# Kernel optimization log

Measured on AMD Instinct MI355X. Metric: run time of the kernel, lower is better.

Reference implementation:

```python
import jax, jax.numpy as jnp
from jax import lax

D_MODEL = 1024
BATCH = 16
SEQ = 256
DEPTH = 2
DEC_BATCH = 4
DEC_SEQ = 2048
PAST_LEN = 256

GRID_W = 64
N_EVEN = (DEPTH + 1) // 2
N_ODD = DEPTH // 2
HEAD_DIM = 64
N_HEADS = 8
N_KV_HEADS = 2
GROUP = N_HEADS // N_KV_HEADS
ATT_WIDTH = N_HEADS * HEAD_DIM
KV_WIDTH = N_KV_HEADS * HEAD_DIM
WINDOW = 128
BLK = 128
ROPE_BASE = 10000.0
CONV_CH = 512
CONV_K = 31
IN_EVEN = ATT_WIDTH + 2 * KV_WIDTH + 2 * CONV_CH
MIX_EVEN = ATT_WIDTH + CONV_CH
LRU_WIDTH = 1024
LRU_BLOCKS = 8
LRU_BW = LRU_WIDTH // LRU_BLOCKS
LRU_CONV_K = 4
LRU_C = 8.0
D_FF = 4 * D_MODEL
EPS = 1e-6
NEG_INF = -1e30


def _rmsnorm(x, g):
    xf = x.astype(jnp.float32)
    y = xf * lax.rsqrt(jnp.mean(xf * xf, axis=-1, keepdims=True) + EPS)
    return (y * g.astype(jnp.float32)).astype(x.dtype)


def _layernorm(x, g, b):
    xf = x.astype(jnp.float32)
    mu = jnp.mean(xf, axis=-1, keepdims=True)
    var = jnp.mean(jnp.square(xf - mu), axis=-1, keepdims=True)
    y = (xf - mu) * lax.rsqrt(var + EPS)
    return (y * g.astype(jnp.float32) + b.astype(jnp.float32)).astype(x.dtype)


def _adaln(cond, w_mod, b_mod):
    return jnp.split(jax.nn.silu(cond) @ w_mod + b_mod, 6, axis=-1)


def _modulate(x, g, shift, scale):
    return _rmsnorm(x, g) * (1 + scale) + shift


def _sq_relu_mlp(h, w1, w2):
    return jnp.square(jax.nn.relu(h @ w1)) @ w2


def _dwconv(x, w, b, pad_l, pad_r):
    y = lax.conv_general_dilated(
        x, w[:, None, :].astype(x.dtype), window_strides=(1,),
        padding=[(pad_l, pad_r)], dimension_numbers=('NWC', 'WIO', 'NWC'),
        feature_group_count=x.shape[-1])
    return y + b


def _rope_axis(x, pos):
    n = x.shape[-1] // 2
    inv = ROPE_BASE ** (-jnp.arange(n, dtype=jnp.float32) / n)
    ang = pos.astype(jnp.float32)[:, None] * inv[None, :]
    cos = jnp.cos(ang)[:, None, :]
    sin = jnp.sin(ang)[:, None, :]
    x1, x2 = x[..., :n], x[..., n:]
    return jnp.concatenate([x1 * cos - x2 * sin, x2 * cos + x1 * sin], axis=-1)


def _axial_rope(x):
    T = x.shape[1]
    rows = T // GRID_W
    row = jnp.repeat(jnp.arange(rows), GRID_W)
    col = jnp.tile(jnp.arange(GRID_W), rows)
    xf = x.astype(jnp.float32)
    h = HEAD_DIM // 2
    out = jnp.concatenate([_rope_axis(xf[..., :h], row), _rope_axis(xf[..., h:], col)], axis=-1)
    return out.astype(x.dtype)


def _attend(q, k, v, mask, sink):
    B, Q = q.shape[0], q.shape[1]
    s = jnp.einsum('bqkgd,bskd->bkgqs', q, k).astype(jnp.float32) * (HEAD_DIM ** -0.5)
    if mask is not None:
        s = jnp.where(mask, s, NEG_INF)
    sink_col = jnp.broadcast_to(sink.astype(jnp.float32)[None, :, :, None, None],
                                (B, N_KV_HEADS, GROUP, Q, 1))
    p = jax.nn.softmax(jnp.concatenate([s, sink_col], axis=-1), axis=-1)[..., :-1]
    return jnp.einsum('bkgqs,bskd->bqkgd', p.astype(v.dtype), v)


def _context_attention(q, k, v, sink):
    B, C = q.shape[0], q.shape[1]
    nq = C // BLK
    qb = q.reshape(B, nq, BLK, N_KV_HEADS, GROUP, HEAD_DIM).transpose(1, 0, 2, 3, 4, 5)
    o = lax.map(lambda qi: _attend(qi, k, v, None, sink), qb)
    return o.transpose(1, 0, 2, 3, 4, 5).reshape(B, C, ATT_WIDTH)


def _latent_attention(q, k, v, ck, cv, sink):
    B, T = q.shape[0], q.shape[1]
    nb = T // BLK
    C = ck.shape[1]
    qb = q.reshape(B, nb, BLK, N_KV_HEADS, GROUP, HEAD_DIM).transpose(1, 0, 2, 3, 4, 5)
    kp = jnp.pad(k, ((0, 0), (BLK, BLK), (0, 0), (0, 0)))
    vp = jnp.pad(v, ((0, 0), (BLK, BLK), (0, 0), (0, 0)))
    a_idx = jnp.arange(BLK)[:, None]
    b_idx = jnp.arange(3 * BLK)[None, :]
    ctx_mask = jnp.ones((BLK, C), dtype=bool)

    def block(args):
        n, qi = args
        kw = lax.dynamic_slice_in_dim(kp, n * BLK, 3 * BLK, axis=1)
        vw = lax.dynamic_slice_in_dim(vp, n * BLK, 3 * BLK, axis=1)
        i = n * BLK + a_idx
        j = n * BLK - BLK + b_idx
        m = (jnp.abs(i - j) <= WINDOW) & (j >= 0) & (j < T)
        return _attend(qi, jnp.concatenate([kw, ck], axis=1), jnp.concatenate([vw, cv], axis=1),
                       jnp.concatenate([m, ctx_mask], axis=1), sink)

    o = lax.map(block, (jnp.arange(nb), qb))
    return o.transpose(1, 0, 2, 3, 4, 5).reshape(B, T, ATT_WIDTH)


def _conformer_conv(u, w, b, g, beta):
    a, gate = jnp.split(u, 2, axis=-1)
    z = _dwconv(a * jax.nn.sigmoid(gate), w, b, CONV_K // 2, CONV_K // 2)
    return jax.nn.silu(_layernorm(z, g, beta))


def _even_split(h, w_in):
    B, T = h.shape[0], h.shape[1]
    q, k, v, u = jnp.split(h @ w_in, [ATT_WIDTH, ATT_WIDTH + KV_WIDTH, ATT_WIDTH + 2 * KV_WIDTH], axis=-1)
    return (q.reshape(B, T, N_HEADS, HEAD_DIM), k.reshape(B, T, N_KV_HEADS, HEAD_DIM),
            v.reshape(B, T, N_KV_HEADS, HEAD_DIM), u)


def _even_ctx(h, w_in, w_out, sink, cw, cb, cg, cbeta):
    q, k, v, u = _even_split(h, w_in)
    o_att = _context_attention(q, k, v, sink.reshape(N_KV_HEADS, GROUP))
    o_conv = _conformer_conv(u, cw, cb, cg, cbeta)
    return jnp.concatenate([o_att, o_conv], axis=-1) @ w_out, k, v


def _even_lat(h, ck, cv, w_in, w_out, sink, cw, cb, cg, cbeta):
    q, k, v, u = _even_split(h, w_in)
    q = _axial_rope(q)
    k = _axial_rope(k)
    o_att = _latent_attention(q, k, v, ck, cv, sink.reshape(N_KV_HEADS, GROUP))
    o_conv = _conformer_conv(u, cw, cb, cg, cbeta)
    return jnp.concatenate([o_att, o_conv], axis=-1) @ w_out


def _lru_coeffs(xc, wa, ba, wx, bx, lam):
    B, T = xc.shape[0], xc.shape[1]
    xb = xc.reshape(B, T, LRU_BLOCKS, LRU_BW)
    r = jax.nn.sigmoid(jnp.einsum('btnc,ncd->btnd', xb, wa.astype(jnp.float32)).reshape(B, T, LRU_WIDTH)
                       + ba.astype(jnp.float32))
    i = jax.nn.sigmoid(jnp.einsum('btnc,ncd->btnd', xb, wx.astype(jnp.float32)).reshape(B, T, LRU_WIDTH)
                       + bx.astype(jnp.float32))
    log_a = -LRU_C * r * jax.nn.softplus(-lam.astype(jnp.float32))
    a = jnp.exp(log_a)
    return a, jnp.sqrt(-jnp.expm1(2.0 * log_a)) * (i * xc)


def _linear_scan(a, b, h0, reverse):
    idx = -1 if reverse else 0
    b = b.at[:, idx].add(a[:, idx] * h0)

    def comb(l, r):
        al, bl = l
        ar, br = r
        return al * ar, ar * bl + br

    _, h = lax.associative_scan(comb, (a, b), reverse=reverse, axis=1)
    return h


def _odd_core(h, h0, w_in, w_out, cw, cb, wa, ba, wx, bx, lam):
    gate_br, rec = jnp.split(h @ w_in, 2, axis=-1)
    xc = _dwconv(rec, cw, cb, 1, 2).astype(jnp.float32)
    a_f, b_f = _lru_coeffs(xc, wa[0], ba[0], wx[0], bx[0], lam[0])
    h_f = _linear_scan(a_f, b_f, h0[:, 0].astype(jnp.float32), False)
    a_b, b_b = _lru_coeffs(xc, wa[1], ba[1], wx[1], bx[1], lam[1])
    h_b = _linear_scan(a_b, b_b, h0[:, 1].astype(jnp.float32), True)
    y = (h_f + h_b).astype(h.dtype) * jax.nn.gelu(gate_br)
    return y @ w_out, h_f, h_b


def setup_inputs(seed: int = 0) -> dict:
    key = jax.random.key(seed)
    ks = jax.random.split(key, 32)

    def nrm(k, shape, scale):
        return jax.random.normal(k, shape, jnp.float32) * scale

    u = jax.random.uniform(ks[28], (N_ODD, 2, LRU_WIDTH), jnp.float32, minval=0.9, maxval=0.999)
    a_init = u ** (1.0 / LRU_C)
    return {
        "x_prompt": nrm(ks[0], (BATCH, SEQ, D_MODEL), 1.0),
        "x_sample": nrm(ks[1], (DEC_BATCH, DEC_SEQ, D_MODEL), 1.0),
        "c": nrm(ks[2], (DEC_BATCH, D_MODEL), 1.0),
        "cache_k": nrm(ks[3], (DEC_BATCH, N_EVEN, PAST_LEN, N_KV_HEADS, HEAD_DIM), 1.0),
        "cache_v": nrm(ks[4], (DEC_BATCH, N_EVEN, PAST_LEN, N_KV_HEADS, HEAD_DIM), 1.0),
        "state_lru": nrm(ks[5], (DEC_BATCH, N_ODD, 2, LRU_WIDTH), 0.5),
        "c_ctx": nrm(ks[6], (D_MODEL,), 1.0),
        "w_mod": nrm(ks[7], (DEPTH, D_MODEL, 6 * D_MODEL), D_MODEL ** -0.5),
        "b_mod": nrm(ks[8], (DEPTH, 6 * D_MODEL), 0.02),
        "norm_mix": 1.0 + nrm(ks[9], (DEPTH, D_MODEL), 0.1),
        "norm_ffn": 1.0 + nrm(ks[10], (DEPTH, D_MODEL), 0.1),
        "w_ff1": nrm(ks[11], (DEPTH, D_MODEL, D_FF), D_MODEL ** -0.5),
        "w_ff2": nrm(ks[12], (DEPTH, D_FF, D_MODEL), D_FF ** -0.5),
        "att_in": nrm(ks[13], (N_EVEN, D_MODEL, IN_EVEN), D_MODEL ** -0.5),
        "att_out": nrm(ks[14], (N_EVEN, MIX_EVEN, D_MODEL), MIX_EVEN ** -0.5),
        "att_sink": nrm(ks[15], (N_EVEN, N_HEADS), 0.5),
        "conv_w": nrm(ks[16], (N_EVEN, CONV_K, CONV_CH), CONV_K ** -0.5),
        "conv_b": nrm(ks[17], (N_EVEN, CONV_CH), 0.02),
        "conv_norm_g": 1.0 + nrm(ks[18], (N_EVEN, CONV_CH), 0.1),
        "conv_norm_b": nrm(ks[19], (N_EVEN, CONV_CH), 0.02),
        "lru_in": nrm(ks[20], (N_ODD, D_MODEL, 2 * LRU_WIDTH), D_MODEL ** -0.5),
        "lru_out": nrm(ks[21], (N_ODD, LRU_WIDTH, D_MODEL), LRU_WIDTH ** -0.5),
        "lru_conv_w": nrm(ks[22], (N_ODD, LRU_CONV_K, LRU_WIDTH), LRU_CONV_K ** -0.5),
        "lru_conv_b": nrm(ks[23], (N_ODD, LRU_WIDTH), 0.02),
        "lru_wa": nrm(ks[24], (N_ODD, 2, LRU_BLOCKS, LRU_BW, LRU_BW), LRU_BW ** -0.5),
        "lru_ba": nrm(ks[25], (N_ODD, 2, LRU_WIDTH), 0.02),
        "lru_wx": nrm(ks[26], (N_ODD, 2, LRU_BLOCKS, LRU_BW, LRU_BW), LRU_BW ** -0.5),
        "lru_bx": nrm(ks[27], (N_ODD, 2, LRU_WIDTH), 0.02),
        "lru_lam": jnp.log(a_init) - jnp.log1p(-a_init),
        "final_norm": 1.0 + nrm(ks[29], (D_MODEL,), 0.1),
    }


def reference(x_prompt, x_sample, c, cache_k, cache_v, state_lru, c_ctx,
              w_mod, b_mod, norm_mix, norm_ffn, w_ff1, w_ff2,
              att_in, att_out, att_sink, conv_w, conv_b, conv_norm_g, conv_norm_b,
              lru_in, lru_out, lru_conv_w, lru_conv_b, lru_wa, lru_ba, lru_wx, lru_bx, lru_lam,
              final_norm):
    y_p = x_prompt
    y_s = x_sample
    cond_ctx = c_ctx[None, None, :]
    cond_lat = c[:, None, :]
    new_k, new_v, new_h = [], [], []
    for li in range(DEPTH):
        mp = _adaln(cond_ctx, w_mod[li], b_mod[li])
        ms = _adaln(cond_lat, w_mod[li], b_mod[li])
        hp = _modulate(y_p, norm_mix[li], mp[0], mp[1])
        hs = _modulate(y_s, norm_mix[li], ms[0], ms[1])
        if li % 2 == 0:
            e = li // 2
            ep = (att_in[e], att_out[e], att_sink[e], conv_w[e], conv_b[e], conv_norm_g[e], conv_norm_b[e])
            op, kp, vp = _even_ctx(hp, *ep)
            new_k.append(kp)
            new_v.append(vp)
            os_ = _even_lat(hs, cache_k[:, e], cache_v[:, e], *ep)
# ... rest of the reference not shown
```

## Files before the change

kernel.hip:

```cpp
#include <hip/hip_runtime.h>
#include <hip/hip_cooperative_groups.h>
#include <cstdio>
#include <cstdint>
namespace cg = cooperative_groups;

#ifndef N_LAUNCH_MODE
#define N_LAUNCH_MODE 1
#endif

#define LAS __attribute__((address_space(3)))
typedef unsigned short bf16_t;
typedef short bf16x8 __attribute__((ext_vector_type(8)));
typedef float f32x4 __attribute__((ext_vector_type(4)));
typedef float f32x2 __attribute__((ext_vector_type(2)));
typedef unsigned u32x4 __attribute__((ext_vector_type(4)));
typedef unsigned u32x2 __attribute__((ext_vector_type(2)));

constexpr int MT = 12288, MCTX = 4096, DM = 1024;
constexpr int NPH = 19;
constexpr size_t MiB = 1024 * 1024;
constexpr size_t WS_MOD = 0;
constexpr size_t WS_SUM = 256 * 1024;
constexpr size_t WS_CK = WS_SUM + 3 * MiB;
constexpr size_t WS_CVT = WS_CK + 256 * 1024;
// ... 359 lines not shown
            float lu[4];
#pragma unroll
            for (int j = 0; j < 4; ++j) { const float e = __expf(-lm4[j]); lu[j] = -8.0f * e * (1.0f - e * (0.5f - e * (0.33333333f - e * 0.25f))); }
#pragma unroll
            for (int ai = 0; ai < 2; ++ai)
#pragma unroll
                for (int m = 0; m < 4; ++m) {
                    const int r = rbase + ai * 128 + m * 16;
                    const u32x2 xw = *(const u32x2*)(XC + (size_t)r * 1024 + chb);
                    const float xc[4] = {bflo(xw.x), bfhi(xw.x), bflo(xw.y), bfhi(xw.y)};
                    const f32x4 pr = acc[ai][0][m][n] + ba4, pi = acc[ai][1][m][n] + bx4;
                    u32x4 w;
#pragma unroll
                    for (int j = 0; j < 4; ++j) { const float rr = sigmoidf_(pr[j]), ii = sigmoidf_(pi[j]); const float la = rr * lu[j];
                        const float a2 = __expf(2.0f * la); const float bb = sqrtf(fmaxf(1.0f - a2, 0.f)) * ii * xc[j]; w[j] = cvt_pk_bf16(la, bb); }
                    *(u32x4*)(LB + ((size_t)dir * MT + r) * 1024 + chb) = w;
                    asm volatile("" ::: "memory");
                }
        }
    }
};

struct TJob { const float* src; bf16_t* dst; int K, N, ldd, kind; };
constexpr int N_ADA = 192, N_TR = 5696, N_CACHE = 32;

__device__ __forceinline__ void phase_prep(const Params& p, LAS unsigned char* lds) {
    const int tid = threadIdx.x;
    unsigned char* ws = p.ws;
    for (int it = blockIdx.x; it < N_ADA + N_TR + N_CACHE; it += gridDim.x) {
        if (it < N_ADA) {
            const int l = it / 96, n0 = (it % 96) * 64;
            LAS float* sc = (LAS float*)lds;
            LAS float* red = (LAS float*)(lds + 20480);
            for (int i = tid; i < 5120; i += 512) { const int j = i >> 10, k = i & 1023; const float x = (j == 0) ? p.in[6][k] : p.in[2][(j - 1) * 1024 + k]; sc[i] = x / (1.0f + __expf(-x)); }
            __syncthreads();
            const int col = tid & 63, kg = tid >> 6;
            const float* w = p.in[7] + (size_t)l * 1024 * 6144 + (size_t)(kg * 128) * 6144 + n0 + col;
            float a0 = 0.f, a1 = 0.f, a2 = 0.f, a3 = 0.f, a4 = 0.f;
#pragma unroll 8
            for (int k = 0; k < 128; ++k) { const float wv = w[(size_t)k * 6144]; const int kk = kg * 128 + k;
                a0 += sc[kk] * wv; a1 += sc[1024 + kk] * wv; a2 += sc[2048 + kk] * wv; a3 += sc[3072 + kk] * wv; a4 += sc[4096 + kk] * wv; }
            red[(kg * 5 + 0) * 64 + col] = a0; red[(kg * 5 + 1) * 64 + col] = a1; red[(kg * 5 + 2) * 64 + col] = a2; red[(kg * 5 + 3) * 64 + col] = a3; red[(kg * 5 + 4) * 64 + col] = a4;
            __syncthreads();
            if (tid < 320) { const int j = tid >> 6; float s = 0.f;
#pragma unroll
                for (int g = 0; g < 8; ++g) s += red[(g * 5 + j) * 64 + col];
                ((float*)(ws + WS_MOD))[(l * 5 + j) * 6144 + n0 + col] = s + p.in[8][l * 6144 + n0 + col]; }
            __syncthreads();
        } else if (it < N_ADA + N_TR) {
            int t = it - N_ADA; TJob j;
            if (t < 448) { j = {p.in[13], (bf16_t*)(ws + WS_WATTIN), 1024, 1792, 1024, 1}; }
            else if ((t -= 448) < 256) { j = {p.in[14], (bf16_t*)(ws + WS_WATTOUT), 1024, 1024, 1024, 0}; }
            else if ((t -= 256) < 2048) { const int l = t >> 10; t &= 1023; j = {p.in[11] + (size_t)l * 1024 * 4096, (bf16_t*)(ws + WS_WFF1) + (size_t)l * 4096 * 1024, 1024, 4096, 1024, 0}; }
            else if ((t -= 2048) < 2048) { const int l = t >> 10; t &= 1023; j = {p.in[12] + (size_t)l * 4096 * 1024, (bf16_t*)(ws + WS_WFF2) + (size_t)l * 1024 * 4096, 4096, 1024, 4096, 0}; }
            else if ((t -= 2048) < 512) { j = {p.in[20], (bf16_t*)(ws + WS_WLRUIN), 1024, 2048, 1024, 0}; }
            else if ((t -= 512) < 256) { j = {p.in[21], (bf16_t*)(ws + WS_WLRUOUT), 1024, 1024, 1024, 0}; }
            else { t -= 256; const int mtx = t >> 2; t &= 3; const int which = mtx >> 4, dir = (mtx >> 3) & 1, blk = mtx & 7;
                j = {(which ? p.in[26] : p.in[24]) + (size_t)(dir * 8 + blk) * 16384, (bf16_t*)(ws + WS_WG) + (size_t)(blk * 512 + dir * 256 + which * 128) * 128, 128, 128, 128, 0}; }
            const int nn = j.N >> 6, k0 = (t / nn) * 64, n0 = (t % nn) * 64;
            LAS bf16_t* tile = (LAS bf16_t*)lds;
#pragma unroll
            for (int ps = 0; ps < 2; ++ps) { const int kk = (tid >> 4) + 32 * ps, n4 = tid & 15;
                const f32x4 v = *(const f32x4*)(j.src + (size_t)(k0 + kk) * j.N + n0 + 4 * n4);
#pragma unroll
                for (int e = 0; e < 4; ++e) tile[(4 * n4 + e) * 72 + kk] = (bf16_t)(cvt_pk_bf16(v[e], 0.f) & 0xffffu); }
            __syncthreads();
            { const int nl = tid >> 3, k8 = tid & 7; int n = n0 + nl;
              if (j.kind == 1 && n >= 768) { const int np = n - 768, sel = np >> 9, chn = np & 511; n = 768 + (chn >> 7) * 256 + sel * 128 + (chn & 127); }
              const u32x4 v = *(const LAS u32x4*)(lds + nl * 144 + k8 * 16);
              *(u32x4*)(j.dst + (size_t)n * j.ldd + k0 + 8 * k8) = v; }
            __syncthreads();
        } else {
            const int ci = it - N_ADA - N_TR;
            bf16_t* cK = (bf16_t*)(ws + WS_CK); bf16_t* cVt = (bf16_t*)(ws + WS_CVT);
            for (int e = tid; e < 4096; e += 512) { const int o = ci * 4096 + e;
                { const int d = o & 63, t = (o >> 6) & 255, kvh = (o >> 14) & 1, b = o >> 15; cK[o] = (bf16_t)(cvt_pk_bf16(p.in[3][((size_t)(b * 256 + t) * 2 + kvh) * 64 + d], 0.f) & 0xffffu); }
                { const int t = o & 255, d = (o >> 8) & 63, kvh = (o >> 14) & 1, b = o >> 15; cVt[o] = (bf16_t)(cvt_pk_bf16(p.in[4][((size_t)(b * 256 + t) * 2 + kvh) * 64 + d], 0.f) & 0xffffu); } }
        }
    }
}

template <int MODE>
__device__ __forceinline__ void phase_norm(const Params& p, const float* gvec, const float* modl, int ch_shift, int ch_scale) {
    const int lane = threadIdx.x & 63, wid = threadIdx.x >> 6;
    bf16_t* HA = (bf16_t*)(p.ws + WS_HA);
    for (int row = blockIdx.x * 8 + wid; row < MT; row += gridDim.x * 8) {
        const float* src = (MODE == 0) ? (row < MCTX ? p.in[0] + (size_t)row * 1024 : p.in[1] + (size_t)(row - MCTX) * 1024) : p.out + (size_t)row * 1024;
        f32x4 v[4]; float ss = 0.f;
#pragma unroll
        for (int i = 0; i < 4; ++i) { v[i] = *(const f32x4*)(src + i * 256 + lane * 4); ss += v[i][0] * v[i][0] + v[i][1] * v[i][1] + v[i][2] * v[i][2] + v[i][3] * v[i][3]; }
#pragma unroll
        for (int o = 32; o >= 1; o >>= 1) ss += __shfl_xor(ss, o);
        const float rstd = rsqrtf(ss * (1.0f / 1024.0f) + 1e-6f);
        const int mi = row < MCTX ? 0 : 1 + ((row - MCTX) >> 11);
#pragma unroll
        for (int i = 0; i < 4; ++i) { const int c = i * 256 + lane * 4; const f32x4 g4 = *(const f32x4*)(gvec + c);
            f32x4 o = v[i] * rstd * g4;
            if (MODE < 2) { const f32x4 sc = *(const f32x4*)(modl + mi * 6144 + ch_scale * 1024 + c), sh = *(const f32x4*)(modl + mi * 6144 + ch_shift * 1024 + c);
                o = o * (sc + 1.0f) + sh;
                u32x2 w; w.x = cvt_pk_bf16(o[0], o[1]); w.y = cvt_pk_bf16(o[2], o[3]); *(u32x2*)(HA + (size_t)row * 1024 + c) = w; }
            else *(f32x4*)(p.out + (size_t)row * 1024 + c) = o; }
    }
}

constexpr int SV_OFF = 128 * 144;
__device__ __forceinline__ void attn_item(const Params& p, LAS unsigned char* lds, int it) {
    const int tid = threadIdx.x, lane = tid & 63, wid = tid >> 6, fr = lane & 15, fq = lane >> 4;
    unsigned char* ws = p.ws;
    const bf16_t* Q = (const bf16_t*)(ws + WS_Q); const bf16_t* Kb = (const bf16_t*)(ws + WS_KB);
    const bf16_t* VtL = (const bf16_t*)(ws + WS_VTL); const bf16_t* VtC = (const bf16_t*)(ws + WS_VTC);
    const bf16_t* cK = (const bf16_t*)(ws + WS_CK); const bf16_t* cVt = (const bf16_t*)(ws + WS_CVT);
    bf16_t* MIX = (bf16_t*)(ws + WS_MIX);
    const bool lat = it < 128;
    int b, kvh, n = 0, row0;
    if (lat) { b = it >> 5; kvh = (it >> 4) & 1; n = it & 15; row0 = MCTX + b * 2048 + n * 128; }
    else { const int i2 = it - 128; b = i2 >> 2; kvh = (i2 >> 1) & 1; row0 = b * 256 + (i2 & 1) * 128; }
    const int g = wid >> 1, qoff = (wid & 1) * 64, h = kvh * 4 + g;
    bf16x8 qreg[4][2];
#pragma unroll
    for (int qs = 0; qs < 4; ++qs)
#pragma unroll
        for (int dh = 0; dh < 2; ++dh) qreg[qs][dh] = *(const bf16x8*)(Q + (size_t)(row0 + qoff + qs * 16 + fr) * 512 + h * 64 + dh * 32 + fq * 8);
    const float sink = p.in[15][h];
    float m_[4], l_[4]; f32x4 o[4][4];
// ... 83 lines not shown
    __syncthreads();
    const f32x4 g0 = *(const f32x4*)(p.in[18] + lane * 8), g1 = *(const f32x4*)(p.in[18] + lane * 8 + 4), be0 = *(const f32x4*)(p.in[19] + lane * 8), be1 = *(const f32x4*)(p.in[19] + lane * 8 + 4);
#pragma unroll 1
    for (int q = 0; q < 4; ++q) { const int t = wid * 4 + q;
        const LAS float* zr = (const LAS float*)(lds + 65536 + t * 2048);
        f32x4 v0 = *(const LAS f32x4*)(zr + lane * 8), v1 = *(const LAS f32x4*)(zr + lane * 8 + 4);
        float s = (v0[0] + v0[1]) + (v0[2] + v0[3]) + (v1[0] + v1[1]) + (v1[2] + v1[3]);
#pragma unroll
        for (int o = 32; o >= 1; o >>= 1) s += __shfl_xor(s, o);
        const float mean = s * (1.0f / 512.0f);
        v0 = v0 - mean; v1 = v1 - mean;
        float qv = (v0[0] * v0[0] + v0[1] * v0[1]) + (v0[2] * v0[2] + v0[3] * v0[3]) + (v1[0] * v1[0] + v1[1] * v1[1]) + (v1[2] * v1[2] + v1[3] * v1[3]);
#pragma unroll
        for (int o = 32; o >= 1; o >>= 1) qv += __shfl_xor(qv, o);
        const float rstd = rsqrtf(qv * (1.0f / 512.0f) + 1e-6f);
        v0 = v0 * rstd * g0 + be0; v1 = v1 * rstd * g1 + be1;
#pragma unroll
        for (int j = 0; j < 4; ++j) { v0[j] = v0[j] * sigmoidf_(v0[j]); v1[j] = v1[j] * sigmoidf_(v1[j]); }
        u32x4 w; w.x = cvt_pk_bf16(v0[0], v0[1]); w.y = cvt_pk_bf16(v0[2], v0[3]); w.z = cvt_pk_bf16(v1[0], v1[1]); w.w = cvt_pk_bf16(v1[2], v1[3]);
        *(u32x4*)(MIX + (size_t)(row0 + t) * 1024 + 512 + lane * 8) = w; }
}

__device__ __forceinline__ void phase_conv4(const Params& p) {
    const bf16_t* R = (const bf16_t*)(p.ws + WS_R); bf16_t* XC = (bf16_t*)(p.ws + WS_HA);
    for (int idx = blockIdx.x * 512 + threadIdx.x; idx < MT * 128; idx += gridDim.x * 512) {
        const int row = idx >> 7, c8 = idx & 127;
        int s0, s1; if (row < MCTX) { s0 = row & ~255; s1 = s0 + 256; } else { s0 = MCTX + ((row - MCTX) & ~2047); s1 = s0 + 2048; }
        f32x4 a0 = *(const f32x4*)(p.in[23] + c8 * 8), a1 = *(const f32x4*)(p.in[23] + c8 * 8 + 4);
#pragma unroll
        for (int k = 0; k < 4; ++k) { const int rr = row + k - 1;
            if (rr >= s0 && rr < s1) { const u32x4 x = *(const u32x4*)(R + (size_t)rr * 1024 + c8 * 8);
                const f32x4 w0 = *(const f32x4*)(p.in[22] + k * 1024 + c8 * 8), w1 = *(const f32x4*)(p.in[22] + k * 1024 + c8 * 8 + 4);
                a0[0] += w0[0] * bflo(x.x); a0[1] += w0[1] * bfhi(x.x); a0[2] += w0[2] * bflo(x.y); a0[3] += w0[3] * bfhi(x.y);
                a1[0] += w1[0] * bflo(x.z); a1[1] += w1[1] * bfhi(x.z); a1[2] += w1[2] * bflo(x.w); a1[3] += w1[3] * bfhi(x.w); } }
        u32x4 w; w.x = cvt_pk_bf16(a0[0], a0[1]); w.y = cvt_pk_bf16(a0[2], a0[3]); w.z = cvt_pk_bf16(a1[0], a1[1]); w.w = cvt_pk_bf16(a1[2], a1[3]);
        *(u32x4*)(XC + (size_t)row * 1024 + c8 * 8) = w;
    }
}

constexpr int CH = 64, NCHUNK = MT / CH;
__device__ __forceinline__ void phase_scan_sum(const Params& p) {
    const unsigned* LB = (const unsigned*)(p.ws + WS_LB); float* SUM = (float*)(p.ws + WS_SUM);
    const int cp = threadIdx.x;
    for (int bi = blockIdx.x; bi < NCHUNK * 2; bi += gridDim.x) {
        const int c = bi >> 1, dir = bi & 1;
        const unsigned* base = LB + ((size_t)dir * MT + (size_t)c * CH) * 1024 + 2 * cp;
        float A0 = 1.f, A1 = 1.f, B0 = 0.f, B1 = 0.f;
#pragma unroll 8
        for (int i = 0; i < CH; ++i) { const int t = dir ? (CH - 1 - i) : i; const u32x2 w = *(const u32x2*)(base + (size_t)t * 1024);
            const float a0 = __expf(bflo(w.x)), a1 = __expf(bflo(w.y)); B0 = a0 * B0 + bfhi(w.x); B1 = a1 * B1 + bfhi(w.y); A0 *= a0; A1 *= a1; }
        *(f32x4*)(SUM + ((size_t)(c * 2 + dir) * 1024 + 2 * cp) * 2) = (f32x4){A0, B0, A1, B1};
    }
}

__device__ __forceinline__ void phase_scan_final(const Params& p) {
    unsigned* LB = (unsigned*)(p.ws + WS_LB); const float* SUM = (const float*)(p.ws + WS_SUM);
    const unsigned* G = (const unsigned*)(p.ws + WS_G); unsigned* YA = (unsigned*)(p.ws + WS_R);
    float* outh = p.out + 13631488;
    const int cp = threadIdx.x;
    for (int c = blockIdx.x; c < NCHUNK; c += gridDim.x) {
        const int row0 = c * CH; const bool ctx = row0 < MCTX;
        int cs0, ncs, b; if (ctx) { b = row0 >> 8; cs0 = b * 4; ncs = 4; } else { b = (row0 - MCTX) >> 11; cs0 = 64 + b * 32; ncs = 32; }
        float hf0 = 0.f, hf1 = 0.f, hb0 = 0.f, hb1 = 0.f;
        if (!ctx) { const f32x2 f = *(const f32x2*)(p.in[5] + (size_t)(b * 2 + 0) * 1024 + 2 * cp), bk = *(const f32x2*)(p.in[5] + (size_t)(b * 2 + 1) * 1024 + 2 * cp); hf0 = f.x; hf1 = f.y; hb0 = bk.x; hb1 = bk.y; }
        for (int cc = cs0; cc < c; ++cc) { const f32x4 s = *(const f32x4*)(SUM + ((size_t)(cc * 2 + 0) * 1024 + 2 * cp) * 2); hf0 = s[0] * hf0 + s[1]; hf1 = s[2] * hf1 + s[3]; }
        for (int cc = cs0 + ncs - 1; cc > c; --cc) { const f32x4 s = *(const f32x4*)(SUM + ((size_t)(cc * 2 + 1) * 1024 + 2 * cp) * 2); hb0 = s[0] * hb0 + s[1]; hb1 = s[2] * hb1 + s[3]; }
        unsigned* lf = LB + ((size_t)row0) * 1024 + 2 * cp;
        const unsigned* lb = LB + ((size_t)MT + row0) * 1024 + 2 * cp;
#pragma unroll 8
        for (int t = 0; t < CH; ++t) { const u32x2 w = *(const u32x2*)(lf + (size_t)t * 1024);
            hf0 = __expf(bflo(w.x)) * hf0 + bfhi(w.x); hf1 = __expf(bflo(w.y)) * hf1 + bfhi(w.y);
            *(f32x2*)(lf + (size_t)t * 1024) = (f32x2){hf0, hf1}; }
        if (ctx && c == cs0 + ncs - 1) *(f32x2*)(outh + (size_t)(b * 2 + 0) * 1024 + 2 * cp) = (f32x2){hf0, hf1};
#pragma unroll 8
        for (int t = CH - 1; t >= 0; --t) { const u32x2 w = *(const u32x2*)(lb + (size_t)t * 1024);
            hb0 = __expf(bflo(w.x)) * hb0 + bfhi(w.x); hb1 = __expf(bflo(w.y)) * hb1 + bfhi(w.y);
            const f32x2 hf = *(const f32x2*)(lf + (size_t)t * 1024); const unsigned gw = G[(size_t)(row0 + t) * 512 + cp];
            YA[(size_t)(row0 + t) * 512 + cp] = cvt_pk_bf16((hf.x + hb0) * bflo(gw), (hf.y + hb1) * bfhi(gw)); }
        if (ctx && c == cs0) *(f32x2*)(outh + (size_t)(b * 2 + 1) * 1024 + 2 * cp) = (f32x2){hb0, hb1};
    }
}

__global__ void __launch_bounds__(512, 2) mega(Params p) {
    extern __shared__ __attribute__((aligned(16))) unsigned char lds_raw[];
    LAS unsigned char* lds = (LAS unsigned char*)lds_raw;
    cg::grid_group grid = cg::this_grid();
    if (threadIdx.x == 0) { *(volatile LAS unsigned*)(lds + 131072) = 0u; *(volatile LAS unsigned*)(lds + 131076) = 0u; }
    __syncthreads();
    XcdBarrier xbar = xcd_barrier_post((unsigned*)(p.ws + WS_BAR), (volatile LAS unsigned*)(lds + 131072));
    if (p.ph_hi > NPH) grid.sync();
    unsigned char* ws = p.ws;
    const float* mod0 = (const float*)(ws + WS_MOD); const float* mod1 = mod0 + 5 * 6144;
    bf16_t* HA = (bf16_t*)(ws + WS_HA);
    const int G_ = gridDim.x, bx = blockIdx.x;
#ifndef REP_MASK
#define REP_MASK 0u
#endif
#define NREP(k) (1 + (int)((REP_MASK >> (k)) & 1u))
#define PH_BEGIN(k) if (p.ph_lo <= (k) && (k) < p.ph_hi) { for (int rep_ = 0; rep_ < NREP(k); ++rep_) {
#define PH_END(k) if (rep_ + 1 < NREP(k) || (k) + 1 < p.ph_hi) xcd_barrier(xbar); } }
    PH_BEGIN(0) phase_prep(p, lds); PH_END(0)
    PH_BEGIN(1) phase_norm<0>(p, p.in[9], mod0, 0, 1); PH_END(1)
    PH_BEGIN(2) { pg8::Gemm g{HA, (const bf16_t*)(ws + WS_WATTIN), MT, 1792, 1024, 1024, 1024, 30, 0}; pg8::StaticOrder S; S.init(MT, 1792, G_, bx);
                  EpiQKVU E{(bf16_t*)(ws + WS_Q), (bf16_t*)(ws + WS_KB), (bf16_t*)(ws + WS_VTL), (bf16_t*)(ws + WS_VTC), (bf16_t*)(ws + WS_U), p.out + 12582912, p.out + 13107200};
                  pg8::gemm_phase(lds, g, S, E); } PH_END(2)
    PH_BEGIN(3) { int it = bx; for (; it < 192; it += G_) attn_item(p, lds, it); for (; it < 192 + 384; it += G_) conv_item(p, lds, it - 192); } PH_END(3)
    PH_BEGIN(4) { pg8::Gemm g{(const bf16_t*)(ws + WS_MIX), (const bf16_t*)(ws + WS_WATTOUT), MT, 1024, 1024, 1024, 1024, 30, 0}; pg8::StaticOrder S; S.init(MT, 1024, G_, bx);
                  EpiResid<true> E{p.in[0], p.in[1], p.out, mod0 + 2 * 1024}; pg8::gemm_phase(lds, g, S, E); } PH_END(4)
    PH_BEGIN(5) phase_norm<1>(p, p.in[10], mod0, 3, 4); PH_END(5)
    PH_BEGIN(6) { pg8::Gemm g{HA, (const bf16_t*)(ws + WS_WFF1), MT, 4096, 1024, 1024, 1024, 30, 0}; pg8::StaticOrder S; S.init(MT, 4096, G_, bx);
                  EpiSqRelu E{(bf16_t*)(ws + WS_F)}; pg8::gemm_phase(lds, g, S, E); } PH_END(6)
    PH_BEGIN(7) { pg8::Gemm g{(const bf16_t*)(ws + WS_F), (const bf16_t*)(ws + WS_WFF2), MT, 1024, 4096, 4096, 4096, 30, 0}; pg8::StaticOrder S; S.init(MT, 1024, G_, bx);
                  EpiResid<false> E{nullptr, nullptr, p.out, mod0 + 5 * 1024}; pg8::gemm_phase(lds, g, S, E); } PH_END(7)
    PH_BEGIN(8) phase_norm<1>(p, p.in[9] + 1024, mod1, 0, 1); PH_END(8)
    PH_BEGIN(9) { pg8::Gemm g{HA, (const bf16_t*)(ws + WS_WLRUIN), MT, 2048, 1024, 1024, 1024, 30, 0}; pg8::StaticOrder S; S.init(MT, 2048, G_, bx);
                  EpiLruIn E{(bf16_t*)(ws + WS_G), (bf16_t*)(ws + WS_R)}; pg8::gemm_phase(lds, g, S, E); } PH_END(9)
    PH_BEGIN(10) phase_conv4(p); PH_END(10)
    PH_BEGIN(11) { int k11 = 128; asm volatile("" : "+s"(k11));
                   pg8::Gemm g{HA, (const bf16_t*)(ws + WS_WG), MT, 4096, k11, 1024, 128, 1, 256}; pg8::StaticOrder S; S.init(MT, 4096, G_, bx);
                   EpiGates E{HA, (unsigned*)(ws + WS_LB), p.in[25], p.in[27], p.in[28]}; pg8::gemm_phase(lds, g, S, E); } PH_END(11)
    PH_BEGIN(12) phase_scan_sum(p); PH_END(12)
    PH_BEGIN(13) phase_scan_final(p); PH_END(13)
    PH_BEGIN(14) { pg8::Gemm g{(const bf16_t*)(ws + WS_R), (const bf16_t*)(ws + WS_WLRUOUT), MT, 1024, 1024, 1024, 1024, 30, 0}; pg8::StaticOrder S; S.init(MT, 1024, G_, bx);
                   EpiResid<false> E{nullptr, nullptr, p.out, mod1 + 2 * 1024}; pg8::gemm_phase(lds, g, S, E); } PH_END(14)
    PH_BEGIN(15) phase_norm<1>(p, p.in[10] + 1024, mod1, 3, 4); PH_END(15)
    PH_BEGIN(16) { pg8::Gemm g{HA, (const bf16_t*)(ws + WS_WFF1) + (size_t)4096 * 1024, MT, 4096, 1024, 1024, 1024, 30, 0}; pg8::StaticOrder S; S.init(MT, 4096, G_, bx);
                   EpiSqRelu E{(bf16_t*)(ws + WS_F)}; pg8::gemm_phase(lds, g, S, E); } PH_END(16)
    PH_BEGIN(17) { pg8::Gemm g{(const bf16_t*)(ws + WS_F), (const bf16_t*)(ws + WS_WFF2) + (size_t)1024 * 4096, MT, 1024, 4096, 4096, 4096, 30, 0}; pg8::StaticOrder S; S.init(MT, 1024, G_, bx);
                   EpiResid<false> E{nullptr, nullptr, p.out, mod1 + 5 * 1024}; pg8::gemm_phase(lds, g, S, E); } PH_END(17)
    PH_BEGIN(18) phase_norm<2>(p, p.in[29], mod0, 0, 0); PH_END(18)
}

extern "C" void kernel_launch(void* const* d_in, const int* in_sizes, int n_in, void* d_out, int out_size, void* d_ws, size_t ws_size, hipStream_t stream) {
    static int grid = 0;
    if (grid == 0) {
        if (n_in != 30 || out_size != 13664256 || ws_size < WS_END) { fprintf(stderr, "kernel_launch: unexpected problem (n_in %d out %d ws %zu)\n", n_in, out_size, ws_size); grid = -1; return; }
// ... 21 lines not shown
```

Before: 1.115 ms.

## Defer weight transposes into idle blocks of later GEMM phases and batch loads

Most of the fp32-to-bf16 weight transposes leave the prep phase. They now run in blocks with index 192 and up during the attention-out and FFN2 GEMM phases, which have only 192 tiles and would otherwise leave the remaining blocks idle. The transposes use wider 256-column tiles. The change also batches global loads ahead of compute in the adaLN GEMV, the RMSNorm rows, the width-4 conv (sliding register window with hoisted weights) and both scan phases, to expose memory-level parallelism. This adds register pressure and depends on the grid being larger than 192 blocks and on each phase's weight transposes being written before the phase that reads them.

```diff
diff --git a/kernel.hip b/kernel.hip
--- a/kernel.hip
+++ b/kernel.hip
@@ -405,12 +405,56 @@
 };
 
 struct TJob { const float* src; bf16_t* dst; int K, N, ldd, kind; };
-constexpr int N_ADA = 192, N_TR = 5696, N_CACHE = 32;
+constexpr int N_ADA = 192, N_TR0 = 176, N_CACHE = 32;
+constexpr int N_TR1 = 512;
+constexpr int N_TR2 = 768;
+
+template <int NC>
+__device__ __forceinline__ void transpose_item(const TJob& j, LAS unsigned char* lds, int k0, int n0) {
+    const int tid = threadIdx.x;
+    constexpr int TPR = NC / 4, RPP = 512 / TPR, NL = 64 / RPP;
+    f32x4 v[NL];
+#pragma unroll
+    for (int i = 0; i < NL; ++i) { const int kk = tid / TPR + RPP * i, n4 = tid % TPR; v[i] = *(const f32x4*)(j.src + (size_t)(k0 + kk) * j.N + n0 + 4 * n4); }
+    LAS bf16_t* tile = (LAS bf16_t*)lds;
+#pragma unroll
+    for (int i = 0; i < NL; ++i) { const int kk = tid / TPR + RPP * i, n4 = tid % TPR;
+#pragma unroll
+        for (int e = 0; e < 4; ++e) tile[(4 * n4 + e) * 72 + kk] = (bf16_t)(cvt_pk_bf16(v[i][e], 0.f) & 0xffffu); }
+    __syncthreads();
+#pragma unroll
+    for (int i = 0; i < NC / 64; ++i) { const int nl = (tid >> 3) + 64 * i, k8 = tid & 7; int n = n0 + nl;
+        if (j.kind == 1 && n >= 768) { const int np = n - 768, sel = np >> 9, chn = np & 511; n = 768 + (chn >> 7) * 256 + sel * 128 + (chn & 127); }
+        const u32x4 w = *(const LAS u32x4*)(lds + nl * 144 + k8 * 16);
+        *(u32x4*)(j.dst + (size_t)n * j.ldd + k0 + 8 * k8) = w; }
+    __syncthreads();
+}
+
+__device__ __forceinline__ void transpose_group(const Params& p, LAS unsigned char* lds, int grp, int t) {
+    unsigned char* ws = p.ws; TJob j;
+    if (grp == 0) {
+        if (t < 112) j = {p.in[13], (bf16_t*)(ws + WS_WATTIN), 1024, 1792, 1024, 1};
+        else { t -= 112; j = {p.in[14], (bf16_t*)(ws + WS_WATTOUT), 1024, 1024, 1024, 0}; }
+    } else if (grp == 1) {
+        if (t < 256) j = {p.in[11], (bf16_t*)(ws + WS_WFF1), 1024, 4096, 1024, 0};
+        else { t -= 256; j = {p.in[12], (bf16_t*)(ws + WS_WFF2), 4096, 1024, 4096, 0}; }
+    } else {
+        if (t < 256) j = {p.in[11] + (size_t)1024 * 4096, (bf16_t*)(ws + WS_WFF1) + (size_t)4096 * 1024, 1024, 4096, 1024, 0};
+        else if ((t -= 256) < 256) j = {p.in[12] + (size_t)4096 * 1024, (bf16_t*)(ws + WS_WFF2) + (size_t)1024 * 4096, 4096, 1024, 4096, 0};
+        else if ((t -= 256) < 128) j = {p.in[20], (bf16_t*)(ws + WS_WLRUIN), 1024, 2048, 1024, 0};
+        else if ((t -= 128) < 64) j = {p.in[21], (bf16_t*)(ws + WS_WLRUOUT), 1024, 1024, 1024, 0};
+        else { t -= 64; const int mtx = t >> 1; const int which = mtx >> 4, dir = (mtx >> 3) & 1, blk = mtx & 7;
+            j = {(which ? p.in[26] : p.in[24]) + (size_t)(dir * 8 + blk) * 16384, (bf16_t*)(ws + WS_WG) + (size_t)(blk * 512 + dir * 256 + which * 128) * 128, 128, 128, 128, 0};
+            transpose_item<128>(j, lds, (t & 1) * 64, 0); return; }
+    }
+    const int nn = j.N >> 8;
+    transpose_item<256>(j, lds, (t / nn) * 64, (t % nn) * 256);
+}
 
 __device__ __forceinline__ void phase_prep(const Params& p, LAS unsigned char* lds) {
     const int tid = threadIdx.x;
     unsigned char* ws = p.ws;
-    for (int it = blockIdx.x; it < N_ADA + N_TR + N_CACHE; it += gridDim.x) {
+    for (int it = blockIdx.x; it < N_ADA + N_TR0 + N_CACHE; it += gridDim.x) {
         if (it < N_ADA) {
             const int l = it / 96, n0 = (it % 96) * 64;
             LAS float* sc = (LAS float*)lds;
@@ -420,9 +464,13 @@
             const int col = tid & 63, kg = tid >> 6;
             const float* w = p.in[7] + (size_t)l * 1024 * 6144 + (size_t)(kg * 128) * 6144 + n0 + col;
             float a0 = 0.f, a1 = 0.f, a2 = 0.f, a3 = 0.f, a4 = 0.f;
-#pragma unroll 8
-            for (int k = 0; k < 128; ++k) { const float wv = w[(size_t)k * 6144]; const int kk = kg * 128 + k;
-                a0 += sc[kk] * wv; a1 += sc[1024 + kk] * wv; a2 += sc[2048 + kk] * wv; a3 += sc[3072 + kk] * wv; a4 += sc[4096 + kk] * wv; }
+#pragma unroll 1
+            for (int kb = 0; kb < 128; kb += 32) { float wv[32];
+#pragma unroll
+                for (int k = 0; k < 32; ++k) wv[k] = w[(size_t)(kb + k) * 6144];
+#pragma unroll
+                for (int k = 0; k < 32; ++k) { const int kk = kg * 128 + kb + k;
+                    a0 += sc[kk] * wv[k]; a1 += sc[1024 + kk] * wv[k]; a2 += sc[2048 + kk] * wv[k]; a3 += sc[3072 + kk] * wv[k]; a4 += sc[4096 + kk] * wv[k]; } }
             red[(kg * 5 + 0) * 64 + col] = a0; red[(kg * 5 + 1) * 64 + col] = a1; red[(kg * 5 + 2) * 64 + col] = a2; red[(kg * 5 + 3) * 64 + col] = a3; red[(kg * 5 + 4) * 64 + col] = a4;
             __syncthreads();
             if (tid < 320) { const int j = tid >> 6; float s = 0.f;
@@ -430,31 +478,10 @@
                 for (int g = 0; g < 8; ++g) s += red[(g * 5 + j) * 64 + col];
                 ((float*)(ws + WS_MOD))[(l * 5 + j) * 6144 + n0 + col] = s + p.in[8][l * 6144 + n0 + col]; }
             __syncthreads();
-        } else if (it < N_ADA + N_TR) {
-            int t = it - N_ADA; TJob j;
-            if (t < 448) { j = {p.in[13], (bf16_t*)(ws + WS_WATTIN), 1024, 1792, 1024, 1}; }
-            else if ((t -= 448) < 256) { j = {p.in[14], (bf16_t*)(ws + WS_WATTOUT), 1024, 1024, 1024, 0}; }
-            else if ((t -= 256) < 2048) { const int l = t >> 10; t &= 1023; j = {p.in[11] + (size_t)l * 1024 * 4096, (bf16_t*)(ws + WS_WFF1) + (size_t)l * 4096 * 1024, 1024, 4096, 1024, 0}; }
-            else if ((t -= 2048) < 2048) { const int l = t >> 10; t &= 1023; j = {p.in[12] + (size_t)l * 4096 * 1024, (bf16_t*)(ws + WS_WFF2) + (size_t)l * 1024 * 4096, 4096, 1024, 4096, 0}; }
-            else if ((t -= 2048) < 512) { j = {p.in[20], (bf16_t*)(ws + WS_WLRUIN), 1024, 2048, 1024, 0}; }
-            else if ((t -= 512) < 256) { j = {p.in[21], (bf16_t*)(ws + WS_WLRUOUT), 1024, 1024, 1024, 0}; }
-            else { t -= 256; const int mtx = t >> 2; t &= 3; const int which = mtx >> 4, dir = (mtx >> 3) & 1, blk = mtx & 7;
-                j = {(which ? p.in[26] : p.in[24]) + (size_t)(dir * 8 + blk) * 16384, (bf16_t*)(ws + WS_WG) + (size_t)(blk * 512 + dir * 256 + which * 128) * 128, 128, 128, 128, 0}; }
-            const int nn = j.N >> 6, k0 = (t / nn) * 64, n0 = (t % nn) * 64;
-            LAS bf16_t* tile = (LAS bf16_t*)lds;
-#pragma unroll
-            for (int ps = 0; ps < 2; ++ps) { const int kk = (tid >> 4) + 32 * ps, n4 = tid & 15;
-                const f32x4 v = *(const f32x4*)(j.src + (size_t)(k0 + kk) * j.N + n0 + 4 * n4);
-#pragma unroll
-                for (int e = 0; e < 4; ++e) tile[(4 * n4 + e) * 72 + kk] = (bf16_t)(cvt_pk_bf16(v[e], 0.f) & 0xffffu); }
-            __syncthreads();
-            { const int nl = tid >> 3, k8 = tid & 7; int n = n0 + nl;
-              if (j.kind == 1 && n >= 768) { const int np = n - 768, sel = np >> 9, chn = np & 511; n = 768 + (chn >> 7) * 256 + sel * 128 + (chn & 127); }
-              const u32x4 v = *(const LAS u32x4*)(lds + nl * 144 + k8 * 16);
-              *(u32x4*)(j.dst + (size_t)n * j.ldd + k0 + 8 * k8) = v; }
-            __syncthreads();
+        } else if (it < N_ADA + N_TR0) {
+            transpose_group(p, lds, 0, it - N_ADA);
         } else {
-            const int ci = it - N_ADA - N_TR;
+            const int ci = it - N_ADA - N_TR0;
             bf16_t* cK = (bf16_t*)(ws + WS_CK); bf16_t* cVt = (bf16_t*)(ws + WS_CVT);
             for (int e = tid; e < 4096; e += 512) { const int o = ci * 4096 + e;
                 { const int d = o & 63, t = (o >> 6) & 255, kvh = (o >> 14) & 1, b = o >> 15; cK[o] = (bf16_t)(cvt_pk_bf16(p.in[3][((size_t)(b * 256 + t) * 2 + kvh) * 64 + d], 0.f) & 0xffffu); }
@@ -467,22 +494,35 @@
 __device__ __forceinline__ void phase_norm(const Params& p, const float* gvec, const float* modl, int ch_shift, int ch_scale) {
     const int lane = threadIdx.x & 63, wid = threadIdx.x >> 6;
     bf16_t* HA = (bf16_t*)(p.ws + WS_HA);
-    for (int row = blockIdx.x * 8 + wid; row < MT; row += gridDim.x * 8) {
-        const float* src = (MODE == 0) ? (row < MCTX ? p.in[0] + (size_t)row * 1024 : p.in[1] + (size_t)(row - MCTX) * 1024) : p.out + (size_t)row * 1024;
-        f32x4 v[4]; float ss = 0.f;
-#pragma unroll
-        for (int i = 0; i < 4; ++i) { v[i] = *(const f32x4*)(src + i * 256 + lane * 4); ss += v[i][0] * v[i][0] + v[i][1] * v[i][1] + v[i][2] * v[i][2] + v[i][3] * v[i][3]; }
-#pragma unroll
-        for (int o = 32; o >= 1; o >>= 1) ss += __shfl_xor(ss, o);
-        const float rstd = rsqrtf(ss * (1.0f / 1024.0f) + 1e-6f);
-        const int mi = row < MCTX ? 0 : 1 + ((row - MCTX) >> 11);
-#pragma unroll
-        for (int i = 0; i < 4; ++i) { const int c = i * 256 + lane * 4; const f32x4 g4 = *(const f32x4*)(gvec + c);
-            f32x4 o = v[i] * rstd * g4;
-            if (MODE < 2) { const f32x4 sc = *(const f32x4*)(modl + mi * 6144 + ch_scale * 1024 + c), sh = *(const f32x4*)(modl + mi * 6144 + ch_shift * 1024 + c);
-                o = o * (sc + 1.0f) + sh;
-                u32x2 w; w.x = cvt_pk_bf16(o[0], o[1]); w.y = cvt_pk_bf16(o[2], o[3]); *(u32x2*)(HA + (size_t)row * 1024 + c) = w; }
-            else *(f32x4*)(p.out + (size_t)row * 1024 + c) = o; }
+    constexpr int RB = 3;
+    const int nw = gridDim.x * 8;
+    for (int row0 = blockIdx.x * 8 + wid; row0 < MT; row0 += nw * RB) {
+        f32x4 v[RB][4];
+#pragma unroll
+        for (int q = 0; q < RB; ++q) { const int row = row0 + q * nw;
+            if (row < MT) { const float* src = (MODE == 0) ? (row < MCTX ? p.in[0] + (size_t)row * 1024 : p.in[1] + (size_t)(row - MCTX) * 1024) : p.out + (size_t)row * 1024;
+#pragma unroll
+                for (int i = 0; i < 4; ++i) v[q][i] = *(const f32x4*)(src + i * 256 + lane * 4); }
+            else {
+#pragma unroll
+                for (int i = 0; i < 4; ++i) v[q][i] = (f32x4){0.f, 0.f, 0.f, 0.f}; } }
+#pragma unroll
+        for (int q = 0; q < RB; ++q) { const int row = row0 + q * nw;
+            float ss = 0.f;
+#pragma unroll
+            for (int i = 0; i < 4; ++i) ss += v[q][i][0] * v[q][i][0] + v[q][i][1] * v[q][i][1] + v[q][i][2] * v[q][i][2] + v[q][i][3] * v[q][i][3];
+#pragma unroll
+            for (int o = 32; o >= 1; o >>= 1) ss += __shfl_xor(ss, o);
+            const float rstd = rsqrtf(ss * (1.0f / 1024.0f) + 1e-6f);
+            if (row < MT) {
+                const int mi = row < MCTX ? 0 : 1 + ((row - MCTX) >> 11);
+#pragma unroll
+                for (int i = 0; i < 4; ++i) { const int c = i * 256 + lane * 4; const f32x4 g4 = *(const f32x4*)(gvec + c);
+                    f32x4 o = v[q][i] * rstd * g4;
+                    if (MODE < 2) { const f32x4 sc = *(const f32x4*)(modl + mi * 6144 + ch_scale * 1024 + c), sh = *(const f32x4*)(modl + mi * 6144 + ch_shift * 1024 + c);
+                        o = o * (sc + 1.0f) + sh;
+                        u32x2 w; w.x = cvt_pk_bf16(o[0], o[1]); w.y = cvt_pk_bf16(o[2], o[3]); *(u32x2*)(HA + (size_t)row * 1024 + c) = w; }
+                    else *(f32x4*)(p.out + (size_t)row * 1024 + c) = o; } } }
     }
 }
 
@@ -612,61 +652,86 @@
 }
 
 __device__ __forceinline__ void phase_conv4(const Params& p) {
-    const bf16_t* R = (const bf16_t*)(p.ws + WS_R); bf16_t* XC = (bf16_t*)(p.ws + WS_HA);
-    for (int idx = blockIdx.x * 512 + threadIdx.x; idx < MT * 128; idx += gridDim.x * 512) {
-        const int row = idx >> 7, c8 = idx & 127;
-        int s0, s1; if (row < MCTX) { s0 = row & ~255; s1 = s0 + 256; } else { s0 = MCTX + ((row - MCTX) & ~2047); s1 = s0 + 2048; }
-        f32x4 a0 = *(const f32x4*)(p.in[23] + c8 * 8), a1 = *(const f32x4*)(p.in[23] + c8 * 8 + 4);
-#pragma unroll
-        for (int k = 0; k < 4; ++k) { const int rr = row + k - 1;
-            if (rr >= s0 && rr < s1) { const u32x4 x = *(const u32x4*)(R + (size_t)rr * 1024 + c8 * 8);
-                const f32x4 w0 = *(const f32x4*)(p.in[22] + k * 1024 + c8 * 8), w1 = *(const f32x4*)(p.in[22] + k * 1024 + c8 * 8 + 4);
-                a0[0] += w0[0] * bflo(x.x); a0[1] += w0[1] * bfhi(x.x); a0[2] += w0[2] * bflo(x.y); a0[3] += w0[3] * bfhi(x.y);
-                a1[0] += w1[0] * bflo(x.z); a1[1] += w1[1] * bfhi(x.z); a1[2] += w1[2] * bflo(x.w); a1[3] += w1[3] * bfhi(x.w); } }
-        u32x4 w; w.x = cvt_pk_bf16(a0[0], a0[1]); w.y = cvt_pk_bf16(a0[2], a0[3]); w.z = cvt_pk_bf16(a1[0], a1[1]); w.w = cvt_pk_bf16(a1[2], a1[3]);
-        *(u32x4*)(XC + (size_t)row * 1024 + c8 * 8) = w;
+    const bf16_t* __restrict__ R = (const bf16_t*)(p.ws + WS_R); bf16_t* __restrict__ XC = (bf16_t*)(p.ws + WS_HA);
+    const int c8 = threadIdx.x & 127, rsub = threadIdx.x >> 7;
+    f32x4 w0[4], w1[4];
+#pragma unroll
+    for (int k = 0; k < 4; ++k) { w0[k] = *(const f32x4*)(p.in[22] + k * 1024 + c8 * 8); w1[k] = *(const f32x4*)(p.in[22] + k * 1024 + c8 * 8 + 4); }
+    const f32x4 b0 = *(const f32x4*)(p.in[23] + c8 * 8), b1 = *(const f32x4*)(p.in[23] + c8 * 8 + 4);
+    for (int g = blockIdx.x; g < MT / 16; g += gridDim.x) {
+        const int r0 = g * 16 + rsub * 4;
+        int s0, s1; if (r0 < MCTX) { s0 = r0 & ~255; s1 = s0 + 256; } else { s0 = MCTX + ((r0 - MCTX) & ~2047); s1 = s0 + 2048; }
+        u32x4 x[7];
+#pragma unroll
+        for (int i = 0; i < 7; ++i) { const int rr = r0 - 1 + i; x[i] = (u32x4){0u, 0u, 0u, 0u}; if (rr >= s0 && rr < s1) x[i] = *(const u32x4*)(R + (size_t)rr * 1024 + c8 * 8); }
+#pragma unroll
+        for (int q = 0; q < 4; ++q) { f32x4 a0 = b0, a1 = b1;
+#pragma unroll
+            for (int k = 0; k < 4; ++k) { const u32x4 xv = x[q + k];
+                a0[0] += w0[k][0] * bflo(xv.x); a0[1] += w0[k][1] * bfhi(xv.x); a0[2] += w0[k][2] * bflo(xv.y); a0[3] += w0[k][3] * bfhi(xv.y);
+                a1[0] += w1[k][0] * bflo(xv.z); a1[1] += w1[k][1] * bfhi(xv.z); a1[2] += w1[k][2] * bflo(xv.w); a1[3] += w1[k][3] * bfhi(xv.w); }
+            u32x4 w; w.x = cvt_pk_bf16(a0[0], a0[1]); w.y = cvt_pk_bf16(a0[2], a0[3]); w.z = cvt_pk_bf16(a1[0], a1[1]); w.w = cvt_pk_bf16(a1[2], a1[3]);
+            *(u32x4*)(XC + (size_t)(r0 + q) * 1024 + c8 * 8) = w; }
     }
 }
 
 constexpr int CH = 64, NCHUNK = MT / CH;
 __device__ __forceinline__ void phase_scan_sum(const Params& p) {
-    const unsigned* LB = (const unsigned*)(p.ws + WS_LB); float* SUM = (float*)(p.ws + WS_SUM);
+    const unsigned* __restrict__ LB = (const unsigned*)(p.ws + WS_LB); float* __restrict__ SUM = (float*)(p.ws + WS_SUM);
     const int cp = threadIdx.x;
     for (int bi = blockIdx.x; bi < NCHUNK * 2; bi += gridDim.x) {
         const int c = bi >> 1, dir = bi & 1;
         const unsigned* base = LB + ((size_t)dir * MT + (size_t)c * CH) * 1024 + 2 * cp;
         float A0 = 1.f, A1 = 1.f, B0 = 0.f, B1 = 0.f;
-#pragma unroll 8
-        for (int i = 0; i < CH; ++i) { const int t = dir ? (CH - 1 - i) : i; const u32x2 w = *(const u32x2*)(base + (size_t)t * 1024);
-            const float a0 = __expf(bflo(w.x)), a1 = __expf(bflo(w.y)); B0 = a0 * B0 + bfhi(w.x); B1 = a1 * B1 + bfhi(w.y); A0 *= a0; A1 *= a1; }
+#pragma unroll 1
+        for (int ib = 0; ib < CH; ib += 16) { u32x2 w[16];
+#pragma unroll
+            for (int i = 0; i < 16; ++i) { const int t = dir ? (CH - 1 - ib - i) : (ib + i); w[i] = *(const u32x2*)(base + (size_t)t * 1024); }
+#pragma unroll
+            for (int i = 0; i < 16; ++i) { const float a0 = __expf(bflo(w[i].x)), a1 = __expf(bflo(w[i].y)); B0 = a0 * B0 + bfhi(w[i].x); B1 = a1 * B1 + bfhi(w[i].y); A0 *= a0; A1 *= a1; } }
         *(f32x4*)(SUM + ((size_t)(c * 2 + dir) * 1024 + 2 * cp) * 2) = (f32x4){A0, B0, A1, B1};
     }
 }
 
 __device__ __forceinline__ void phase_scan_final(const Params& p) {
-    unsigned* LB = (unsigned*)(p.ws + WS_LB); const float* SUM = (const float*)(p.ws + WS_SUM);
-    const unsigned* G = (const unsigned*)(p.ws + WS_G); unsigned* YA = (unsigned*)(p.ws + WS_R);
-    float* outh = p.out + 13631488;
+    unsigned* LB = (unsigned*)(p.ws + WS_LB); const float* __restrict__ SUM = (const float*)(p.ws + WS_SUM);
+    const unsigned* __restrict__ G = (const unsigned*)(p.ws + WS_G); unsigned* __restrict__ YA = (unsigned*)(p.ws + WS_R);
+    float* __restrict__ outh = p.out + 13631488;
     const int cp = threadIdx.x;
     for (int c = blockIdx.x; c < NCHUNK; c += gridDim.x) {
         const int row0 = c * CH; const bool ctx = row0 < MCTX;
         int cs0, ncs, b; if (ctx) { b = row0 >> 8; cs0 = b * 4; ncs = 4; } else { b = (row0 - MCTX) >> 11; cs0 = 64 + b * 32; ncs = 32; }
         float hf0 = 0.f, hf1 = 0.f, hb0 = 0.f, hb1 = 0.f;
         if (!ctx) { const f32x2 f = *(const f32x2*)(p.in[5] + (size_t)(b * 2 + 0) * 1024 + 2 * cp), bk = *(const f32x2*)(p.in[5] + (size_t)(b * 2 + 1) * 1024 + 2 * cp); hf0 = f.x; hf1 = f.y; hb0 = bk.x; hb1 = bk.y; }
-        for (int cc = cs0; cc < c; ++cc) { const f32x4 s = *(const f32x4*)(SUM + ((size_t)(cc * 2 + 0) * 1024 + 2 * cp) * 2); hf0 = s[0] * hf0 + s[1]; hf1 = s[2] * hf1 + s[3]; }
-        for (int cc = cs0 + ncs - 1; cc > c; --cc) { const f32x4 s = *(const f32x4*)(SUM + ((size_t)(cc * 2 + 1) * 1024 + 2 * cp) * 2); hb0 = s[0] * hb0 + s[1]; hb1 = s[2] * hb1 + s[3]; }
+        const int nf = c - cs0, nb = cs0 + ncs - 1 - c;
+        for (int k0 = 0; k0 < nf; k0 += 8) { f32x4 sv[8];
+#pragma unroll
+            for (int k = 0; k < 8; ++k) { sv[k] = (f32x4){1.f, 0.f, 1.f, 0.f}; if (k0 + k < nf) sv[k] = *(const f32x4*)(SUM + ((size_t)((cs0 + k0 + k) * 2 + 0) * 1024 + 2 * cp) * 2); }
+#pragma unroll
+            for (int k = 0; k < 8; ++k) { hf0 = sv[k][0] * hf0 + sv[k][1]; hf1 = sv[k][2] * hf1 + sv[k][3]; } }
+        for (int k0 = 0; k0 < nb; k0 += 8) { f32x4 sv[8];
+#pragma unroll
+            for (int k = 0; k < 8; ++k) { sv[k] = (f32x4){1.f, 0.f, 1.f, 0.f}; if (k0 + k < nb) sv[k] = *(const f32x4*)(SUM + ((size_t)((cs0 + ncs - 1 - k0 - k) * 2 + 1) * 1024 + 2 * cp) * 2); }
+#pragma unroll
+            for (int k = 0; k < 8; ++k) { hb0 = sv[k][0] * hb0 + sv[k][1]; hb1 = sv[k][2] * hb1 + sv[k][3]; } }
         unsigned* lf = LB + ((size_t)row0) * 1024 + 2 * cp;
         const unsigned* lb = LB + ((size_t)MT + row0) * 1024 + 2 * cp;
-#pragma unroll 8
-        for (int t = 0; t < CH; ++t) { const u32x2 w = *(const u32x2*)(lf + (size_t)t * 1024);
-            hf0 = __expf(bflo(w.x)) * hf0 + bfhi(w.x); hf1 = __expf(bflo(w.y)) * hf1 + bfhi(w.y);
-            *(f32x2*)(lf + (size_t)t * 1024) = (f32x2){hf0, hf1}; }
+#pragma unroll 1
+        for (int tb = 0; tb < CH; tb += 16) { u32x2 w[16];
+#pragma unroll
+            for (int i = 0; i < 16; ++i) w[i] = *(const u32x2*)(lf + (size_t)(tb + i) * 1024);
+#pragma unroll
+            for (int i = 0; i < 16; ++i) { hf0 = __expf(bflo(w[i].x)) * hf0 + bfhi(w[i].x); hf1 = __expf(bflo(w[i].y)) * hf1 + bfhi(w[i].y);
+                *(f32x2*)(lf + (size_t)(tb + i) * 1024) = (f32x2){hf0, hf1}; } }
         if (ctx && c == cs0 + ncs - 1) *(f32x2*)(outh + (size_t)(b * 2 + 0) * 1024 + 2 * cp) = (f32x2){hf0, hf1};
-#pragma unroll 8
-        for (int t = CH - 1; t >= 0; --t) { const u32x2 w = *(const u32x2*)(lb + (size_t)t * 1024);
-            hb0 = __expf(bflo(w.x)) * hb0 + bfhi(w.x); hb1 = __expf(bflo(w.y)) * hb1 + bfhi(w.y);
-            const f32x2 hf = *(const f32x2*)(lf + (size_t)t * 1024); const unsigned gw = G[(size_t)(row0 + t) * 512 + cp];
-            YA[(size_t)(row0 + t) * 512 + cp] = cvt_pk_bf16((hf.x + hb0) * bflo(gw), (hf.y + hb1) * bfhi(gw)); }
+#pragma unroll 1
+        for (int tb = CH - 16; tb >= 0; tb -= 16) { u32x2 w[16]; f32x2 hf[16]; unsigned gw[16];
+#pragma unroll
+            for (int i = 0; i < 16; ++i) { const int t = tb + 15 - i; w[i] = *(const u32x2*)(lb + (size_t)t * 1024); hf[i] = *(const f32x2*)(lf + (size_t)t * 1024); gw[i] = G[(size_t)(row0 + t) * 512 + cp]; }
+#pragma unroll
+            for (int i = 0; i < 16; ++i) { const int t = tb + 15 - i;
+                hb0 = __expf(bflo(w[i].x)) * hb0 + bfhi(w[i].x); hb1 = __expf(bflo(w[i].y)) * hb1 + bfhi(w[i].y);
+                YA[(size_t)(row0 + t) * 512 + cp] = cvt_pk_bf16((hf[i].x + hb0) * bflo(gw[i]), (hf[i].y + hb1) * bfhi(gw[i])); } }
         if (ctx && c == cs0) *(f32x2*)(outh + (size_t)(b * 2 + 1) * 1024 + 2 * cp) = (f32x2){hb0, hb1};
     }
 }
@@ -696,12 +761,14 @@
                   pg8::gemm_phase(lds, g, S, E); } PH_END(2)
     PH_BEGIN(3) { int it = bx; for (; it < 192; it += G_) attn_item(p, lds, it); for (; it < 192 + 384; it += G_) conv_item(p, lds, it - 192); } PH_END(3)
     PH_BEGIN(4) { pg8::Gemm g{(const bf16_t*)(ws + WS_MIX), (const bf16_t*)(ws + WS_WATTOUT), MT, 1024, 1024, 1024, 1024, 30, 0}; pg8::StaticOrder S; S.init(MT, 1024, G_, bx);
-                  EpiResid<true> E{p.in[0], p.in[1], p.out, mod0 + 2 * 1024}; pg8::gemm_phase(lds, g, S, E); } PH_END(4)
+                  EpiResid<true> E{p.in[0], p.in[1], p.out, mod0 + 2 * 1024}; pg8::gemm_phase(lds, g, S, E);
+                  if (bx >= 192) for (int t = bx - 192; t < N_TR1; t += G_ - 192) transpose_group(p, lds, 1, t); } PH_END(4)
     PH_BEGIN(5) phase_norm<1>(p, p.in[10], mod0, 3, 4); PH_END(5)
     PH_BEGIN(6) { pg8::Gemm g{HA, (const bf16_t*)(ws + WS_WFF1), MT, 4096, 1024, 1024, 1024, 30, 0}; pg8::StaticOrder S; S.init(MT, 4096, G_, bx);
                   EpiSqRelu E{(bf16_t*)(ws + WS_F)}; pg8::gemm_phase(lds, g, S, E); } PH_END(6)
     PH_BEGIN(7) { pg8::Gemm g{(const bf16_t*)(ws + WS_F), (const bf16_t*)(ws + WS_WFF2), MT, 1024, 4096, 4096, 4096, 30, 0}; pg8::StaticOrder S; S.init(MT, 1024, G_, bx);
-                  EpiResid<false> E{nullptr, nullptr, p.out, mod0 + 5 * 1024}; pg8::gemm_phase(lds, g, S, E); } PH_END(7)
+                  EpiResid<false> E{nullptr, nullptr, p.out, mod0 + 5 * 1024}; pg8::gemm_phase(lds, g, S, E);
+                  if (bx >= 192) for (int t = bx - 192; t < N_TR2; t += G_ - 192) transpose_group(p, lds, 2, t); } PH_END(7)
     PH_BEGIN(8) phase_norm<1>(p, p.in[9] + 1024, mod1, 0, 1); PH_END(8)
     PH_BEGIN(9) { pg8::Gemm g{HA, (const bf16_t*)(ws + WS_WLRUIN), MT, 2048, 1024, 1024, 1024, 30, 0}; pg8::StaticOrder S; S.init(MT, 2048, G_, bx);
                   EpiLruIn E{(bf16_t*)(ws + WS_G), (bf16_t*)(ws + WS_R)}; pg8::gemm_phase(lds, g, S, E); } PH_END(9)
```

After: 1.048 ms. 1.06x faster.
